# Optimization experiments

Measured on AMD Instinct MI355X. Metric: run time of the kernel, lower is better.

## Reference

```python
import math
import jax
import jax.numpy as jnp
from jax import lax

D_MODEL = 1024
BATCH = 2
SEQ = 16384
DEPTH = 4

N_NSA_HEADS = 8
N_KV_HEADS = 2
GQA_GROUP = N_NSA_HEADS // N_KV_HEADS
HEAD_DIM = 64
NSA_WIDTH = N_NSA_HEADS * HEAD_DIM
KV_WIDTH = N_KV_HEADS * HEAD_DIM
N_BRANCHES = 3
N_GATES = N_BRANCHES * N_NSA_HEADS
CMP_BLOCK = 32
CMP_STRIDE = 16
CMP_HIDDEN = 4 * HEAD_DIM
SLC_BLOCK = 64
SLC_TOPK = 16
N_LOCAL_BLOCKS = 2
WINDOW = 512
Q_BLOCK = 128
GMLP_WIDTH = D_MODEL - NSA_WIDTH
N_GMLP_GROUPS = 8
GMLP_GROUP_DIM = GMLP_WIDTH // N_GMLP_GROUPS
GMLP_CHUNK = 128
IN_WIDTH = NSA_WIDTH + 6 * KV_WIDTH + N_GATES + 2 * GMLP_WIDTH
D_FF = ((8 * D_MODEL + 3 * 256 - 1) // (3 * 256)) * 256
N_BUCKETS = 32
REL_MAX_DISTANCE = 128
RMS_EPS = 1e-6
LN_EPS = 1e-5


def rms_norm(x, g):
    xf = x.astype(jnp.float32)
    y = xf * lax.rsqrt(jnp.mean(xf * xf, axis=-1, keepdims=True) + RMS_EPS)
    return (y * g.astype(jnp.float32)).astype(x.dtype)


def layer_norm(x, g, b):
    xf = x.astype(jnp.float32)
    mu = jnp.mean(xf, axis=-1, keepdims=True)
    var = jnp.mean(jnp.square(xf - mu), axis=-1, keepdims=True)
    y = (xf - mu) * lax.rsqrt(var + LN_EPS)
    return (y * g.astype(jnp.float32) + b.astype(jnp.float32)).astype(x.dtype)


def t5_bucket(dist):
    n = jnp.maximum(dist, 0)
    max_exact = N_BUCKETS // 2
    nf = jnp.maximum(n, max_exact).astype(jnp.float32)
    large = max_exact + (jnp.log(nf / max_exact) / math.log(REL_MAX_DISTANCE / max_exact)
                         * (N_BUCKETS - max_exact)).astype(jnp.int32)
    return jnp.where(n < max_exact, n, jnp.minimum(large, N_BUCKETS - 1))


def bias_shared(table, dist):
    b = table.astype(jnp.float32)[t5_bucket(dist)]
    return b.transpose(2, 0, 1).reshape(N_KV_HEADS, GQA_GROUP, *dist.shape)


def bias_grouped(table, dist):
    tab = table.astype(jnp.float32).reshape(N_BUCKETS, N_KV_HEADS, GQA_GROUP)
    b = jax.vmap(lambda t, d: t[d], in_axes=(1, 1), out_axes=1)(tab, t5_bucket(dist))
    return b.transpose(0, 1, 4, 2, 3)


def masked_softmax(logits, mask):
    lg = jnp.where(mask, logits.astype(jnp.float32), -jnp.inf)
    m = jnp.max(lg, axis=-1, keepdims=True)
    m = jnp.where(jnp.isfinite(m), m, 0.0)
    e = jnp.where(mask, jnp.exp(lg - m), 0.0)
    return e / jnp.maximum(jnp.sum(e, axis=-1, keepdims=True), 1e-30)


def compress_tokens(t, pos_emb, w1, w2):
    B, G, S, dh = t.shape
    r = CMP_BLOCK // CMP_STRIDE
    n_chunks = S // CMP_STRIDE
    n_cmp = n_chunks - r + 1
    chunks = t.reshape(B, G, n_chunks, CMP_STRIDE, dh)
    blocks = jnp.concatenate([chunks[:, :, i:i + n_cmp] for i in range(r)], axis=3)
    blocks = (blocks + pos_emb).reshape(B, G, n_cmp, CMP_BLOCK * dh)
    return jax.nn.gelu(blocks @ w1) @ w2


gather_blocks = jax.vmap(jax.vmap(lambda blocks, ix: blocks[ix]))


def nsa_gmlp_mixer(h, w_in, cmp_pos_k, cmp_w1_k, cmp_w2_k, cmp_pos_v, cmp_w1_v, cmp_w2_v,
                   gmlp_ln_g, gmlp_ln_b, gmlp_w_s, gmlp_b_s, w_out, rel_bias):
    B, S, _ = h.shape
    G, R, dh = N_KV_HEADS, GQA_GROUP, HEAD_DIM
    proj = jnp.einsum("bsd,de->bse", h, w_in)
    sizes = [NSA_WIDTH] + [KV_WIDTH] * 6 + [N_GATES, GMLP_WIDTH]
    points = [sum(sizes[:i + 1]) for i in range(len(sizes))]
    q, k_c, v_c, k_s, v_s, k_w, v_w, gate_logits, u, v = jnp.split(proj, points, axis=-1)

    def heads_kv(t):
        return t.reshape(B, S, G, dh).transpose(0, 2, 1, 3)

    q = q.reshape(B, S, G, R, dh).transpose(0, 2, 3, 1, 4) * (HEAD_DIM ** -0.5)
    gates = jax.nn.sigmoid(gate_logits.astype(jnp.float32)).reshape(B, S, G, R, N_BRANCHES)
    gates = gates.transpose(0, 2, 3, 1, 4)

    kc = compress_tokens(heads_kv(k_c), cmp_pos_k, cmp_w1_k, cmp_w2_k)
    vc = compress_tokens(heads_kv(v_c), cmp_pos_v, cmp_w1_v, cmp_w2_v)
    n_cmp = kc.shape[2]
    cmp_start = jnp.arange(n_cmp, dtype=jnp.int32) * CMP_STRIDE
    cmp_end = cmp_start + (CMP_BLOCK - 1)

    n_slc = S // SLC_BLOCK
    ks_blocks = heads_kv(k_s).reshape(B, G, n_slc, SLC_BLOCK, dh)
    vs_blocks = heads_kv(v_s).reshape(B, G, n_slc, SLC_BLOCK, dh)
    slc_start = jnp.arange(n_slc, dtype=jnp.int32) * SLC_BLOCK
    ov = (jnp.minimum(cmp_start[:, None] + CMP_BLOCK, slc_start[None, :] + SLC_BLOCK)
          - jnp.maximum(cmp_start[:, None], slc_start[None, :]))
    overlap = jnp.maximum(ov, 0).astype(jnp.float32) / CMP_BLOCK
    k_sel = min(SLC_TOPK, n_slc)

    pad = ((0, 0), (0, 0), (WINDOW, 0), (0, 0))
    kw_pad = jnp.pad(heads_kv(k_w), pad)
    vw_pad = jnp.pad(heads_kv(v_w), pad)

    def query_block(qi):
        s0 = qi * Q_BLOCK
        tq = s0 + jnp.arange(Q_BLOCK, dtype=jnp.int32)
        qb = lax.dynamic_slice_in_dim(q, s0, Q_BLOCK, axis=3)
        gb = lax.dynamic_slice_in_dim(gates, s0, Q_BLOCK, axis=3)

        d_c = tq[:, None] - cmp_end[None, :]
        lg_c = jnp.einsum("bgrqd,bgkd->bgrqk", qb, kc).astype(jnp.float32) + bias_shared(rel_bias, d_c)
        p_c = masked_softmax(lg_c, d_c >= 0)
        o_c = jnp.einsum("bgrqk,bgkd->bgrqd", p_c.astype(vc.dtype), vc)

        imp = jnp.einsum("bgrqk,kn->bgqn", p_c, overlap)
        jq = (tq // SLC_BLOCK)[:, None]
        blk = jnp.arange(n_slc, dtype=jnp.int32)[None, :]
        forced = (blk == 0) | ((blk <= jq) & (blk > jq - N_LOCAL_BLOCKS))
        score = jnp.where(forced, jnp.inf, jnp.where(blk <= jq, imp, -jnp.inf))
        _, idx = lax.top_k(score, k_sel)
        kb = gather_blocks(ks_blocks, idx).reshape(B, G, Q_BLOCK, k_sel * SLC_BLOCK, dh)
        vb = gather_blocks(vs_blocks, idx).reshape(B, G, Q_BLOCK, k_sel * SLC_BLOCK, dh)
        key_pos = (idx[..., None] * SLC_BLOCK + jnp.arange(SLC_BLOCK, dtype=jnp.int32)
                   ).reshape(B, G, Q_BLOCK, k_sel * SLC_BLOCK)
        d_s = tq[None, None, :, None] - key_pos
        lg_s = jnp.einsum("bgrqd,bgqkd->bgrqk", qb, kb).astype(jnp.float32) + bias_grouped(rel_bias, d_s)
        p_s = masked_softmax(lg_s, (d_s >= 0)[:, :, None])
        o_s = jnp.einsum("bgrqk,bgqkd->bgrqd", p_s.astype(vb.dtype), vb)

        kwb = lax.dynamic_slice_in_dim(kw_pad, s0, WINDOW + Q_BLOCK, axis=2)
        vwb = lax.dynamic_slice_in_dim(vw_pad, s0, WINDOW + Q_BLOCK, axis=2)
        kpos = s0 - WINDOW + jnp.arange(WINDOW + Q_BLOCK, dtype=jnp.int32)
        d_w = tq[:, None] - kpos[None, :]
        mask_w = (d_w >= 0) & (d_w < WINDOW) & (kpos[None, :] >= 0)
        lg_w = jnp.einsum("bgrqd,bgkd->bgrqk", qb, kwb).astype(jnp.float32) + bias_shared(rel_bias, d_w)
        p_w = masked_softmax(lg_w, mask_w)
        o_w = jnp.einsum("bgrqk,bgkd->bgrqd", p_w.astype(vwb.dtype), vwb)

        o = gb[..., 0:1] * o_c + gb[..., 1:2] * o_s + gb[..., 2:3] * o_w
        return o.astype(h.dtype)

    o = lax.map(query_block, jnp.arange(S // Q_BLOCK, dtype=jnp.int32))
    nsa_out = o.transpose(1, 0, 4, 2, 3, 5).reshape(B, S, NSA_WIDTH)

    z_u = jax.nn.gelu(u)
    z_v = layer_norm(jax.nn.gelu(v), gmlp_ln_g, gmlp_ln_b)
    n_chunks = S // GMLP_CHUNK
    zv = z_v.reshape(B, n_chunks, GMLP_CHUNK, N_GMLP_GROUPS, GMLP_GROUP_DIM)
    causal = jnp.tril(jnp.ones((GMLP_CHUNK, GMLP_CHUNK), dtype=bool))
    w_s = jnp.where(causal, gmlp_w_s, 0.0).astype(zv.dtype)
    sv = jnp.einsum("gts,bnsgd->bntgd", w_s, zv) + gmlp_b_s.T[None, None, :, :, None]
    gm = (z_u.reshape(B, n_chunks, GMLP_CHUNK, N_GMLP_GROUPS, GMLP_GROUP_DIM) * sv).reshape(B, S, GMLP_WIDTH)

    mixed = jnp.concatenate([nsa_out, gm.astype(h.dtype)], axis=-1)
    return jnp.einsum("bse,ed->bsd", mixed, w_out)


def swiglu_ffn(h, w_gate_up, w_down):
    gate, up = jnp.split(jnp.einsum("bsd,df->bsf", h, w_gate_up), 2, axis=-1)
    return jnp.einsum("bsf,fd->bsd", jax.nn.silu(gate) * up, w_down)


def setup_inputs(seed: int = 0) -> dict:
    key = jax.random.key(seed)
    ks = jax.random.split(key, 20)
    f32 = jnp.float32
    L = DEPTH

    def nrm(k, shape, scale):
        return jax.random.normal(k, shape, f32) * scale

    def gain(k, shape):
        return 1.0 + 0.05 * jax.random.normal(k, shape, f32)

    return {
        "x": nrm(ks[0], (BATCH, SEQ, D_MODEL), 1.0),
        "rel_bias": nrm(ks[1], (N_BUCKETS, N_NSA_HEADS), 0.5),
        "norm_mix_pre": gain(ks[2], (L, D_MODEL)),
        "norm_mix_post": gain(ks[3], (L, D_MODEL)),
        "norm_ffn_pre": gain(ks[4], (L, D_MODEL)),
        "norm_ffn_post": gain(ks[5], (L, D_MODEL)),
        "w_in": nrm(ks[6], (L, D_MODEL, IN_WIDTH), D_MODEL ** -0.5),
        "cmp_pos_k": nrm(ks[7], (L, CMP_BLOCK, HEAD_DIM), 0.1),
        "cmp_w1_k": nrm(ks[8], (L, CMP_BLOCK * HEAD_DIM, CMP_HIDDEN), (CMP_BLOCK * HEAD_DIM) ** -0.5),
        "cmp_w2_k": nrm(ks[9], (L, CMP_HIDDEN, HEAD_DIM), CMP_HIDDEN ** -0.5),
        "cmp_pos_v": nrm(ks[10], (L, CMP_BLOCK, HEAD_DIM), 0.1),
        "cmp_w1_v": nrm(ks[11], (L, CMP_BLOCK * HEAD_DIM, CMP_HIDDEN), (CMP_BLOCK * HEAD_DIM) ** -0.5),
        "cmp_w2_v": nrm(ks[12], (L, CMP_HIDDEN, HEAD_DIM), CMP_HIDDEN ** -0.5),
        "gmlp_ln_g": gain(ks[13], (L, GMLP_WIDTH)),
        "gmlp_ln_b": nrm(ks[14], (L, GMLP_WIDTH), 0.02),
        "gmlp_w_s": nrm(ks[15], (L, N_GMLP_GROUPS, GMLP_CHUNK, GMLP_CHUNK), GMLP_CHUNK ** -0.5),
        "gmlp_b_s": gain(ks[16], (L, N_GMLP_GROUPS, GMLP_CHUNK)),
        "w_out": nrm(ks[17], (L, D_MODEL, D_MODEL), D_MODEL ** -0.5),
        "w_gate_up": nrm(ks[18], (L, D_MODEL, 2 * D_FF), D_MODEL ** -0.5),
        "w_down": nrm(ks[19], (L, D_FF, D_MODEL), D_FF ** -0.5),
    }


def reference(x, rel_bias, norm_mix_pre, norm_mix_post, norm_ffn_pre, norm_ffn_post, w_in,
              cmp_pos_k, cmp_w1_k, cmp_w2_k, cmp_pos_v, cmp_w1_v, cmp_w2_v,
              gmlp_ln_g, gmlp_ln_b, gmlp_w_s, gmlp_b_s, w_out, w_gate_up, w_down):
    h = x
    for l in range(DEPTH):
        mix = nsa_gmlp_mixer(rms_norm(h, norm_mix_pre[l]), w_in[l],
                             cmp_pos_k[l], cmp_w1_k[l], cmp_w2_k[l],
                             cmp_pos_v[l], cmp_w1_v[l], cmp_w2_v[l],
                             gmlp_ln_g[l], gmlp_ln_b[l], gmlp_w_s[l], gmlp_b_s[l],
                             w_out[l], rel_bias)
        h = h + rms_norm(mix, norm_mix_post[l])
        ffn = swiglu_ffn(rms_norm(h, norm_ffn_pre[l]), w_gate_up[l], w_down[l])
        h = h + rms_norm(ffn, norm_ffn_post[l])
    return h
```

## Files before the change

### kernel.hip

```cpp
#include <hip/hip_runtime.h>
#include <hip/hip_cooperative_groups.h>
#include <cstdio>
#include <cstdint>
namespace cg = cooperative_groups;

#define LAS __attribute__((address_space(3)))
typedef unsigned short bf16_t;
typedef short bf16x8 __attribute__((ext_vector_type(8)));
typedef short s16x4 __attribute__((ext_vector_type(4)));
typedef float f32x2 __attribute__((ext_vector_type(2)));
typedef float f32x4 __attribute__((ext_vector_type(4)));
typedef float f32x16 __attribute__((ext_vector_type(16)));
typedef unsigned u32x2 __attribute__((ext_vector_type(2)));
typedef unsigned u32x4 __attribute__((ext_vector_type(4)));
typedef long l64x2 __attribute__((ext_vector_type(2)));

#ifndef REP_PA
#define REP_PA 1
#endif
#ifndef REP_PB
#define REP_PB 1
#endif
#ifndef REP_PC
#define REP_PC 1
// ... 5 lines not shown
#define REP_PF 1
#endif
#ifndef REP_PG
#define REP_PG 1
#endif
#ifndef SYNC_REP
#define SYNC_REP 1
#endif
#define GSYNC() do { for (int _r = 0; _r < SYNC_REP; ++_r) xcd_barrier((unsigned*)P_ws(p), (volatile LAS unsigned*)(lds + LDS_BYTES - 64)); } while (0)
#ifndef NSA_ENABLE
#define NSA_ENABLE 1
#endif

constexpr int NB = 2, S = 16384, DM = 1024, DEPTH = 4, MT = NB * S;
constexpr int INW = 2328, NINP = 2560, DFF = 2816, NGU = 2 * DFF;
constexpr int NCMP = 1024;
constexpr float RMS_EPS = 1e-6f, LN_EPS = 1e-5f;
constexpr float LOG2E = 1.4426950408889634f;
constexpr float QSCALE = 0.125f * LOG2E;
constexpr int NWAVES = 8, NTHREADS = 512;
constexpr int LDS_BYTES = 156672;

constexpr size_t MiB = 1u << 20;
constexpr size_t WS_W = 1 * MiB, W_LAYER = 26 * MiB;
constexpr size_t W_IN = 0, W_OUT = 5 * MiB, W_GU = 7 * MiB, W_DN = 18 * MiB, W_C1K = 23 * MiB + 512 * 1024, W_C1V = 24 * MiB + 512 * 1024,
                 W_C2K = 25 * MiB + 512 * 1024, W_C2V = W_C2K + 64 * 1024, W_CBK = W_C2V + 64 * 1024, W_CBV = W_CBK + 4096;
constexpr size_t WS_AN = 105 * MiB;
constexpr size_t WS_R1 = 169 * MiB;
constexpr size_t R_Q = 0, R_ZU = 32 * MiB, R_ZV = 64 * MiB, R_KC = 96 * MiB, R_VC = 105 * MiB, R_KS = 114 * MiB, R_VST = 122 * MiB, R_KW = 130 * MiB,
                 R_VWT = 138 * MiB, R_GATES = 146 * MiB, R_HID = 150 * MiB, R_KCMP = 154 * MiB, R_VCMPT = 155 * MiB;
constexpr size_t WS_MIX = 345 * MiB;
constexpr size_t WS_HB = WS_MIX + 64 * MiB;
constexpr size_t WS_RS = 256 * 1024;
constexpr size_t WS_END = 473 * MiB;

struct Params {
    const float* in[20];
    float* out;
    unsigned char* ws;
};

typedef const __attribute__((address_space(4))) unsigned char* kargp_t;
__device__ __forceinline__ void* karg_ld(int byte_off) {
    kargp_t k = (kargp_t)__builtin_amdgcn_kernarg_segment_ptr();
    int off = byte_off; asm volatile("" : "+s"(off));
    return *(void* const __attribute__((address_space(4)))*)(k + off);
}
__device__ __forceinline__ const float* P_in(const Params&, int i) { return (const float*)karg_ld(8 * i); }
__device__ __forceinline__ float* P_out(const Params&) { return (float*)karg_ld(160); }
__device__ __forceinline__ unsigned char* P_ws(const Params&) { return (unsigned char*)karg_ld(168); }
__device__ __forceinline__ unsigned cvt_pk_bf16(float lo, float hi) { unsigned r; asm volatile("v_cvt_pk_bf16_f32 %0, %1, %2" : "=v"(r) : "v"(lo), "v"(hi)); return r; }
__device__ __forceinline__ float fast_exp2(float x) { return __builtin_amdgcn_exp2f(x); }
__device__ __forceinline__ float fast_rcp(float x) { return __builtin_amdgcn_rcpf(x); }
__device__ __forceinline__ float gelu_tanh(float x) { const float u = x + 0.044715f * x * x * x; return x * fast_rcp(1.0f + fast_exp2(-2.3022081982f * u)); }
__device__ __forceinline__ float silu_f(float x) { return x * fast_rcp(1.0f + fast_exp2(-LOG2E * x)); }
__device__ __forceinline__ float sigmoid_f(float x) { return fast_rcp(1.0f + fast_exp2(-LOG2E * x)); }
__device__ __forceinline__ float wave_sum(float v) {
#pragma unroll
    for (int o = 1; o < 64; o <<= 1) v += __shfl_xor(v, o);
    return v;
}
__device__ __forceinline__ float wave_max(float v) {
#pragma unroll
    for (int o = 1; o < 64; o <<= 1) v = fmaxf(v, __shfl_xor(v, o));
    return v;
}
// ... 7 lines not shown
    return xhalf_max(x);
}
__device__ __forceinline__ float wave_sum_fast(float x) {
    x += dpp_f<0xB1>(x); x += dpp_f<0x4E>(x); x += dpp_f<0x141>(x); x += dpp_f<0x128>(x);
    auto s = __builtin_amdgcn_permlane16_swap(__float_as_uint(x), __float_as_uint(x), false, false); x = __uint_as_float(s[0]) + __uint_as_float(s[1]);
    return xhalf_sum(x);
}
__device__ __forceinline__ float bf2f(bf16_t b) { return __uint_as_float(((unsigned)b) << 16); }
#define LAUNDER(x) asm volatile("" : "+v"(x))
#define MFMA32(a, b, c) __builtin_amdgcn_mfma_f32_32x32x16_bf16((a), (b), (c), 0, 0, 0)

namespace pg8 {
constexpr int BM = 256, BK = 64, HALF = 128, HTB = HALF * BK * 2, STAGE_BYTES = 8 * HTB, NXCD = 8, WGM = 8;
__host__ __device__ __forceinline__ int lds_byte(int r, int c) { const int st = (r >> 4) * 2 + (c >> 5), rr = r & 15, cc = c & 31, ob = rr * 64 + cc * 2; return st * 1024 + (ob ^ (((ob >> 9) & 1) << 5)); }
__host__ __device__ __forceinline__ void stage_rc(int b, int& R, int& C) { const int st = b / 1024, sb = b % 1024, swz = sb ^ (((sb >> 9) & 1) << 5); R = (st >> 1) * 16 + swz / 64; C = (st & 1) * 32 + (swz % 64) / 2; }
__host__ __device__ __forceinline__ int perm32(int rho) { const int n = rho >> 4, i = rho & 15; return 8 * (i >> 2) + 4 * n + (i & 3); }

struct Unit { int pm, pn; };
struct Gemm { const bf16_t* A; const bf16_t* Bt; int M, N, K, lda; };

struct StaticOrder {
    int nM, nN, nwg, G, c, lim;
    __device__ __forceinline__ void init(int M, int N, int G_, int c_, int reps = 1) { nM = M / BM; nN = N / BM; nwg = nM * nN; G = G_; c = c_; const int per = (c < nwg) ? (nwg - c + G - 1) / G : 0; lim = per * reps; }
    __device__ __forceinline__ bool next(int i, Unit& u) const {
        if (i >= lim) return false;
        const int per = (nwg - c + G - 1) / G; const long L = (long)(i % per) * G + c;
        int wgid = (int)L; { const int q = nwg / NXCD, r = nwg % NXCD, xcd = wgid % NXCD, off = wgid / NXCD; wgid = (xcd < r ? xcd * (q + 1) : r * (q + 1) + (xcd - r) * q) + off; }
        const int nig = WGM * nN, gid = wgid / nig, fm = gid * WGM, gsz = (nM - fm) < WGM ? (nM - fm) : WGM;
        u.pm = fm + ((wgid % nig) % gsz); u.pn = (wgid % nig) / gsz; return true;
    }
};

struct EpiF32 {
    static constexpr bool PERM = false;
    float* C; int ldc;
    __device__ __forceinline__ void operator()(const f32x4 (&acc)[2][2][4][2], const Unit& u, int wr, int wc, int fr, int fq) const {
        const int row0 = u.pm * BM + wr * 64 + fr, col0 = u.pn * BM + wc * 32 + 4 * fq;
#pragma unroll
        for (int ai = 0; ai < 2; ++ai)
#pragma unroll
            for (int m = 0; m < 4; ++m) { float* rowp = C + (size_t)(row0 + ai * HALF + m * 16) * ldc + col0;
#pragma unroll
                for (int bj = 0; bj < 2; ++bj)
#pragma unroll
                    for (int n = 0; n < 2; ++n) *(f32x4*)(rowp + bj * HALF + n * 16) = acc[ai][bj][m][n]; }
    }
};

struct EpiBf16 {
    static constexpr bool PERM = true;
    bf16_t* C; int ldc;
    __device__ __forceinline__ void operator()(const f32x4 (&acc)[2][2][4][2], const Unit& u, int wr, int wc, int fr, int fq) const {
        const int row0 = u.pm * BM + wr * 64 + fr, col0 = u.pn * BM + wc * 32 + 8 * fq;
#pragma unroll
        for (int ai = 0; ai < 2; ++ai)
#pragma unroll
            for (int m = 0; m < 4; ++m) { bf16_t* rowp = C + (size_t)(row0 + ai * HALF + m * 16) * ldc + col0;
#pragma unroll
                for (int bj = 0; bj < 2; ++bj) { const f32x4 v0 = acc[ai][bj][m][0], v1 = acc[ai][bj][m][1];
                    u32x4 w; w.x = cvt_pk_bf16(v0[0], v0[1]); w.y = cvt_pk_bf16(v0[2], v0[3]); w.z = cvt_pk_bf16(v1[0], v1[1]); w.w = cvt_pk_bf16(v1[2], v1[3]);
                    *(u32x4*)(rowp + bj * HALF) = w; } }
    }
};

struct EpiGU {
    static constexpr bool PERM = true;
    bf16_t* act; const float* rs;
    __device__ __forceinline__ void operator()(const f32x4 (&acc)[2][2][4][2], const Unit& u, int wr, int wc, int fr, int fq) const {
        const int row0 = u.pm * BM + wr * 64 + fr, col0 = u.pn * HALF + wc * 32 + 8 * fq;
        float rrv[2][4];
#pragma unroll
        for (int ai = 0; ai < 2; ++ai)
#pragma unroll
            for (int m = 0; m < 4; ++m) rrv[ai][m] = rs[row0 + ai * HALF + m * 16];
#pragma unroll
        for (int ai = 0; ai < 2; ++ai)
#pragma unroll
            for (int m = 0; m < 4; ++m) {
                const float rr = rrv[ai][m];
                const f32x4 g0 = acc[ai][0][m][0] * rr, g1 = acc[ai][0][m][1] * rr, u0 = acc[ai][1][m][0] * rr, u1 = acc[ai][1][m][1] * rr;
                u32x4 w;
                w.x = cvt_pk_bf16(silu_f(g0[0]) * u0[0], silu_f(g0[1]) * u0[1]); w.y = cvt_pk_bf16(silu_f(g0[2]) * u0[2], silu_f(g0[3]) * u0[3]);
                w.z = cvt_pk_bf16(silu_f(g1[0]) * u1[0], silu_f(g1[1]) * u1[1]); w.w = cvt_pk_bf16(silu_f(g1[2]) * u1[2], silu_f(g1[3]) * u1[3]);
                *(u32x4*)(act + (size_t)(row0 + ai * HALF + m * 16) * DFF + col0) = w;
            }
    }
};

struct EpiCmp1 {
    static constexpr bool PERM = true;
    bf16_t* hid; const float* cbias;
    __device__ __forceinline__ void operator()(const f32x4 (&acc)[2][2][4][2], const Unit& u, int wr, int wc, int fr, int fq) const {
        const int row0 = u.pm * BM + wr * 64 + fr;
#pragma unroll
        for (int bj = 0; bj < 2; ++bj) {
            const int col0 = bj * HALF + wc * 32 + 8 * fq;
            const f32x4 b0 = *(const f32x4*)(cbias + col0), b1 = *(const f32x4*)(cbias + col0 + 4);
#pragma unroll
            for (int ai = 0; ai < 2; ++ai)
#pragma unroll
                for (int m = 0; m < 4; ++m) {
                    const f32x4 v0 = acc[ai][bj][m][0] + b0, v1 = acc[ai][bj][m][1] + b1;
                    u32x4 w;
                    w.x = cvt_pk_bf16(gelu_tanh(v0[0]), gelu_tanh(v0[1])); w.y = cvt_pk_bf16(gelu_tanh(v0[2]), gelu_tanh(v0[3]));
                    w.z = cvt_pk_bf16(gelu_tanh(v1[0]), gelu_tanh(v1[1])); w.w = cvt_pk_bf16(gelu_tanh(v1[2]), gelu_tanh(v1[3]));
                    *(u32x4*)(hid + (size_t)(row0 + ai * HALF + m * 16) * 256 + col0) = w;
                }
        }
    }
};

struct EpiIn {
    static constexpr bool PERM = true;
    unsigned char* r1;
    const float* rs;
    __device__ __forceinline__ void operator()(const f32x4 (&acc)[2][2][4][2], const Unit& u, int wr, int wc, int fr, int fq) const {
        const int pn = u.pn;
        float rrv[2][4];
#pragma unroll
        for (int ai = 0; ai < 2; ++ai)
#pragma unroll
            for (int m = 0; m < 4; ++m) rrv[ai][m] = rs[u.pm * BM + ai * HALF + wr * 64 + m * 16 + fr];
#pragma unroll
        for (int ai = 0; ai < 2; ++ai)
#pragma unroll
            for (int m = 0; m < 4; ++m) {
                const int row = u.pm * BM + ai * HALF + wr * 64 + m * 16 + fr;
                const int b = row >> 14, s = row & (S - 1);
                const float rr = rrv[ai][m];
#pragma unroll
                for (int bj = 0; bj < 2; ++bj) {
                    f32x4 v0 = acc[ai][bj][m][0] * rr, v1 = acc[ai][bj][m][1] * rr;
                    const int cw = bj * HALF + wc * 32 + 8 * fq;
                    if (pn < 2) {
                        v0 = v0 * QSCALE; v1 = v1 * QSCALE;
                        u32x4 w; w.x = cvt_pk_bf16(v0[0], v0[1]); w.y = cvt_pk_bf16(v0[2], v0[3]); w.z = cvt_pk_bf16(v1[0], v1[1]); w.w = cvt_pk_bf16(v1[2], v1[3]);
                        *(u32x4*)((bf16_t*)(r1 + R_Q) + (size_t)row * 512 + pn * 256 + cw) = w;
                    } else if (pn < 5) {
                        const int g = wc >> 1, d = (wc & 1) * 32 + 8 * fq, bg = b * 2 + g;
                        if (pn == 2) {
                            bf16_t* base = (bf16_t*)(r1 + (bj == 0 ? R_KC : R_VC));
                            u32x4 w; w.x = cvt_pk_bf16(v0[0], v0[1]); w.y = cvt_pk_bf16(v0[2], v0[3]); w.z = cvt_pk_bf16(v1[0], v1[1]); w.w = cvt_pk_bf16(v1[2], v1[3]);
                            *(u32x4*)(base + ((size_t)bg * S + s) * 64 + d) = w;
                        } else if (pn == 3) {
                            if (bj == 0) {
                                v0 = v0 * 0.25f; v1 = v1 * 0.25f;
// ... 8 lines not shown
                                const int w2 = __builtin_amdgcn_cvt_pk_fp8_f32(v1[0], v1[1], 0, false), w3 = __builtin_amdgcn_cvt_pk_fp8_f32(v1[2], v1[3], 0, false);
                                dst[0] = (unsigned char)(w0 & 0xff); dst[16] = (unsigned char)((w0 >> 8) & 0xff); dst[32] = (unsigned char)(w1 & 0xff); dst[48] = (unsigned char)((w1 >> 8) & 0xff);
                                dst[64] = (unsigned char)(w2 & 0xff); dst[80] = (unsigned char)((w2 >> 8) & 0xff); dst[96] = (unsigned char)(w3 & 0xff); dst[112] = (unsigned char)((w3 >> 8) & 0xff);
                            }
                        } else if (bj == 0) {
                            bf16_t* base = (bf16_t*)(r1 + R_KW);
                            u32x4 w; w.x = cvt_pk_bf16(v0[0], v0[1]); w.y = cvt_pk_bf16(v0[2], v0[3]); w.z = cvt_pk_bf16(v1[0], v1[1]); w.w = cvt_pk_bf16(v1[2], v1[3]);
                            *(u32x4*)(base + (size_t)bg * S * 64 + (size_t)(s >> 5) * 2048 + (d >> 4) * 512 + ((d >> 3) & 1) * 256 + (s & 31) * 8) = w;
                        } else {
                            const int kk = s & 31;
                            bf16_t* dst = (bf16_t*)(r1 + R_VWT) + (size_t)bg * S * 64 + (size_t)(s >> 5) * 2048 + (d >> 5) * 1024 + (kk >> 4) * 512 + ((kk >> 2) & 1) * 256 + (d & 31) * 8 + ((kk >> 3) & 1) * 4 + (kk & 3);
                            const unsigned w0 = cvt_pk_bf16(v0[0], v0[1]), w1 = cvt_pk_bf16(v0[2], v0[3]), w2 = cvt_pk_bf16(v1[0], v1[1]), w3 = cvt_pk_bf16(v1[2], v1[3]);
                            dst[0] = (bf16_t)(w0 & 0xffff); dst[8] = (bf16_t)(w0 >> 16); dst[16] = (bf16_t)(w1 & 0xffff); dst[24] = (bf16_t)(w1 >> 16);
                            dst[32] = (bf16_t)(w2 & 0xffff); dst[40] = (bf16_t)(w2 >> 16); dst[48] = (bf16_t)(w3 & 0xffff); dst[56] = (bf16_t)(w3 >> 16);
                        }
                    } else if (pn < 9) {
                        bf16_t* base = (bf16_t*)(r1 + ((pn < 7) ? R_ZU : R_ZV)); const int ct = (pn < 7) ? (pn - 5) : (pn - 7);
                        u32x4 w;
                        w.x = cvt_pk_bf16(gelu_tanh(v0[0]), gelu_tanh(v0[1])); w.y = cvt_pk_bf16(gelu_tanh(v0[2]), gelu_tanh(v0[3]));
                        w.z = cvt_pk_bf16(gelu_tanh(v1[0]), gelu_tanh(v1[1])); w.w = cvt_pk_bf16(gelu_tanh(v1[2]), gelu_tanh(v1[3]));
                        *(u32x4*)(base + (size_t)row * 512 + ct * 256 + cw) = w;
                    } else {
                        if (bj == 0 && wc == 0 && fq < 3) {
                            float* gp = (float*)(r1 + R_GATES) + (size_t)row * 24 + 8 * fq;
                            *(f32x4*)gp = (f32x4){sigmoid_f(v0[0]), sigmoid_f(v0[1]), sigmoid_f(v0[2]), sigmoid_f(v0[3])};
                            *(f32x4*)(gp + 4) = (f32x4){sigmoid_f(v1[0]), sigmoid_f(v1[1]), sigmoid_f(v1[2]), sigmoid_f(v1[3])};
                        }
                    }
                }
            }
    }
};

template <class Epi>
__device__ __forceinline__ void gemm_phase(LAS unsigned char* lds, const Gemm g, const StaticOrder& S, const Epi& E) {
    int tid = threadIdx.x; LAUNDER(tid);
    const int wid = __builtin_amdgcn_readfirstlane(tid >> 6), lane = tid & 63, wr = wid >> 2, wc = wid & 3, fr = lane & 15, fq = lane >> 4;
    const int K = g.K, nt = K / BK, lda = g.lda;
    unsigned voffA[2], voffB[2];
#pragma unroll
    for (int i = 0; i < 2; ++i) { int R, C; stage_rc(tid * 16 + i * 8192, R, C); const int Rb = Epi::PERM ? ((R & ~31) + perm32(R & 31)) : R;
        voffA[i] = (unsigned)(R * lda + C) * 2u; voffB[i] = (unsigned)(Rb * K + C) * 2u; }
    const size_t kstep = (size_t)(BK * 2);
    const size_t hA = (size_t)HALF * lda * 2, hB = (size_t)HALF * K * 2;
    const size_t tA = 2 * hA, tB = 2 * hB;
    const unsigned ldsw = (unsigned)wid * 1024u;
    const int aoff = lds_byte(wr * 64 + fr, fq * 8), boff = lds_byte(wc * 32 + fr, fq * 8);
#define PG8_SA(b, h) (((b) * 2 + (h)) * HTB)
#define PG8_SB(b, h) ((4 + (b) * 2 + (h)) * HTB)
#define PG8_STAGE(bufoff, gbase, voff) do { _Pragma("unroll") for (int _i = 0; _i < 2; ++_i) \
        __builtin_amdgcn_global_load_lds((const unsigned*)((const char*)(gbase) + (voff)[_i]), (LAS unsigned*)(lds + (bufoff) + ldsw + _i * 8192), 16, 0, 0); } while (0)
#define PG8_LDA(dst, b, h) do { _Pragma("unroll") for (int m = 0; m < 4; ++m) _Pragma("unroll") for (int k = 0; k < 2; ++k) dst[m][k] = *(const LAS bf16x8*)(lds + PG8_SA(b, h) + aoff + m * 2048 + k * 1024); } while (0)
#define PG8_LDB(dst, b, h) do { _Pragma("unroll") for (int n = 0; n < 2; ++n) _Pragma("unroll") for (int k = 0; k < 2; ++k) dst[n][k] = *(const LAS bf16x8*)(lds + PG8_SB(b, h) + boff + n * 2048 + k * 1024); } while (0)
#define PG8_MMA(ai, bj, At, Bt) do { __builtin_amdgcn_s_setprio(1); _Pragma("unroll") for (int m = 0; m < 4; ++m) _Pragma("unroll") for (int n = 0; n < 2; ++n) _Pragma("unroll") for (int k = 0; k < 2; ++k) \
        acc[ai][bj][m][n] = __builtin_amdgcn_mfma_f32_16x16x32_bf16(Bt[n][k], At[m][k], acc[ai][bj][m][n], 0, 0, 0); __builtin_amdgcn_s_setprio(0); } while (0)
#define PG8_WAIT_V(n) asm volatile("s_waitcnt vmcnt(" #n ")" ::: "memory")
#define PG8_WAIT_L(n) asm volatile("s_waitcnt lgkmcnt(" #n ")" ::: "memory")
#define PG8_BAR __builtin_amdgcn_s_barrier()
#define PG8_SCHED __builtin_amdgcn_sched_barrier(0)
    Unit cur, nxt; int ui = 0;
    if (!S.next(0, cur)) return;
    f32x4 acc[2][2][4][2];
#pragma unroll
    for (int a = 0; a < 2; ++a)
#pragma unroll
        for (int b = 0; b < 2; ++b)
#pragma unroll
            for (int m = 0; m < 4; ++m)
#pragma unroll
                for (int n = 0; n < 2; ++n) acc[a][b][m][n] = (f32x4){0.f, 0.f, 0.f, 0.f};
    bf16x8 At[4][2], B0[2][2], B1[2][2];
    const char* cA = (const char*)g.A + (size_t)cur.pm * tA; const char* cB = (const char*)g.Bt + (size_t)cur.pn * tB;
    PG8_STAGE(PG8_SB(0, 0), cB, voffB); PG8_STAGE(PG8_SB(0, 1), cB + hB, voffB); PG8_STAGE(PG8_SA(0, 0), cA, voffA); PG8_STAGE(PG8_SA(0, 1), cA + hA, voffA);
    if (wr == 1) PG8_BAR;
    PG8_WAIT_V(2); PG8_BAR;
    PG8_STAGE(PG8_SB(1, 0), cB + kstep, voffB); PG8_STAGE(PG8_SA(1, 0), cA + kstep, voffA); PG8_STAGE(PG8_SB(1, 1), cB + hB + kstep, voffB);
    PG8_WAIT_V(6); PG8_BAR;
    for (;;) {
        const bool has_next = S.next(ui + 1, nxt);
        const char* nA = has_next ? (const char*)g.A + (size_t)nxt.pm * tA : cA; const char* nB = has_next ? (const char*)g.Bt + (size_t)nxt.pn * tB : cB;
        for (int t = 0; t < nt; t += 2) {
            const bool last = (t == nt - 2);
            const char* a1 = cA + (size_t)(t + 1) * kstep;
            const char* a2 = last ? nA : cA + (size_t)(t + 2) * kstep; const char* b2 = last ? nB : cB + (size_t)(t + 2) * kstep;
            const char* a3 = a2 + kstep; const char* b3 = b2 + kstep;
            PG8_LDB(B0, 0, 0); PG8_LDB(B1, 0, 1); PG8_SCHED; PG8_LDA(At, 0, 0); PG8_STAGE(PG8_SA(1, 1), a1 + hA, voffA);
            PG8_WAIT_V(8); PG8_WAIT_L(0); PG8_BAR; PG8_MMA(0, 0, At, B0); PG8_MMA(0, 1, At, B1); PG8_BAR; PG8_SCHED;
            PG8_LDA(At, 0, 1); PG8_STAGE(PG8_SB(0, 0), b2, voffB); PG8_STAGE(PG8_SB(0, 1), b2 + hB, voffB); PG8_STAGE(PG8_SA(0, 0), a2, voffA);
            PG8_WAIT_V(8); PG8_WAIT_L(0); PG8_BAR; PG8_MMA(1, 0, At, B0); PG8_MMA(1, 1, At, B1); PG8_BAR; PG8_SCHED;
            PG8_LDB(B0, 1, 0); PG8_LDB(B1, 1, 1); PG8_SCHED; PG8_LDA(At, 1, 0); PG8_STAGE(PG8_SA(0, 1), a2 + hA, voffA);
            PG8_WAIT_V(8); PG8_WAIT_L(0); PG8_BAR; PG8_MMA(0, 0, At, B0); PG8_MMA(0, 1, At, B1); PG8_BAR; PG8_SCHED;
            PG8_LDA(At, 1, 1); PG8_STAGE(PG8_SB(1, 0), b3, voffB); PG8_STAGE(PG8_SB(1, 1), b3 + hB, voffB); PG8_STAGE(PG8_SA(1, 0), a3, voffA);
            PG8_WAIT_V(8); PG8_WAIT_L(0); PG8_BAR; PG8_MMA(1, 0, At, B0); PG8_MMA(1, 1, At, B1); PG8_BAR; PG8_SCHED;
        }
        if (wr == 0) PG8_BAR;
        E(acc, cur, wr, wc, fr, fq);
        if (!has_next) break;
#pragma unroll
        for (int a = 0; a < 2; ++a)
#pragma unroll
            for (int b = 0; b < 2; ++b)
#pragma unroll
                for (int m = 0; m < 4; ++m)
#pragma unroll
                    for (int n = 0; n < 2; ++n) acc[a][b][m][n] = (f32x4){0.f, 0.f, 0.f, 0.f};
        cur = nxt; cA = nA; cB = nB; ++ui;
        if (wr == 1) PG8_BAR;
    }
    PG8_WAIT_V(0);
    PG8_BAR;
#undef PG8_SA
#undef PG8_SB
#undef PG8_STAGE
#undef PG8_LDA
#undef PG8_LDB
#undef PG8_MMA
#undef PG8_WAIT_V
#undef PG8_WAIT_L
#undef PG8_BAR
#undef PG8_SCHED
}
}

template <int MAP> __device__ __forceinline__ int src_col(int n) {
    if (MAP == 0) return n;
    if (MAP == 1) { if (n < 1280) return n; if (n < 2304) return n + 24; if (n < 2328) return n - 1024; return -1; }
    const int t = n >> 8, w = n & 255; return (w < 128) ? (128 * t + w) : (DFF + 128 * t + (w - 128));
}
constexpr int TP = 65;
// ... 740 lines not shown
        if (old + 1u == (gen + 1u) * nloc) {
            __builtin_amdgcn_fence(__ATOMIC_RELEASE, "agent");
            asm volatile("s_waitcnt vmcnt(0)" ::: "memory");
            const unsigned og = xb_add(&bar[XB_TOP], 1u);
            const unsigned tg = og / nx;
            if (og + 1u == (tg + 1u) * nx) xb_add(&bar[XB_TOPGEN], 1u);
            else XB_SPIN(xb_ld(&bar[XB_TOPGEN]) == tg, bar);
            __builtin_amdgcn_fence(__ATOMIC_ACQUIRE, "agent");
            xb_add(&bar[XB_XGEN(x)], 1u);
            asm volatile("s_waitcnt vmcnt(0)" ::: "memory");
        } else {
            XB_SPIN(xb_ld(&bar[XB_XGEN(x)]) == gen, bar);
            __builtin_amdgcn_fence(__ATOMIC_ACQUIRE, "agent");
            asm volatile("s_waitcnt vmcnt(0)" ::: "memory");
        }
    }
    __syncthreads();
}

__global__ void __launch_bounds__(NTHREADS, 2) fwd_megakernel(Params p) {
    extern __shared__ __attribute__((aligned(16))) unsigned char lds_raw[];
    LAS unsigned char* lds = (LAS unsigned char*)lds_raw;
    cg::grid_group grid = cg::this_grid();
#define TID_F ({ int _t = threadIdx.x; LAUNDER(_t); _t; })
#define LANE_F (TID_F & 63)
#define WAVE_F (__builtin_amdgcn_readfirstlane(TID_F >> 6))
    const int G = gridDim.x, bx = blockIdx.x;
    const int NGW = G * NWAVES;
#define GW_F (bx * NWAVES + WAVE_F)
#define FRESH_WS unsigned char* ws = P_ws(p); bf16_t* AN = (bf16_t*)(ws + WS_AN); float* MIX = (float*)(ws + WS_MIX); (void)AN; (void)MIX

    { const int tid = TID_F; if (tid < 16) ((LAS unsigned*)(lds + LDS_BYTES - 64))[tid] = 0u; }
    if (bx == 0) { unsigned* barw = (unsigned*)P_ws(p); for (int i = TID_F; i < XCD_BAR_WORDS; i += NTHREADS) barw[i] = 0u; }
    __syncthreads();
    {
        FRESH_WS;
        const int tid = TID_F, lane = tid & 63, wave = __builtin_amdgcn_readfirstlane(tid >> 6), gw = bx * NWAVES + wave;
        LAS float* scr = (LAS float*)(lds + wave * 17408);
        for (int layer = 0; layer < DEPTH; ++layer) {
            unsigned char* wl = ws + WS_W + (size_t)layer * W_LAYER;
            const int I_IN = 16 * (NINP / 64), I_OUT = 16 * 16, I_GU = 16 * (NGU / 64), I_DN = 44 * 16, I_C1 = 32 * 4, I_C2 = 4 * 1;
            const int NIT = I_IN + I_OUT + I_GU + I_DN + 2 * I_C1 + 2 * I_C2;
            for (int it = gw; it < NIT; it += NGW) {
                int r = it;
                if (r < I_IN) { transpose_item<1>(P_in(p, 6) + (size_t)layer * DM * INW, DM, INW, (bf16_t*)(wl + W_IN), NINP / 64, r, scr, lane, P_in(p, 2) + layer * DM); continue; } r -= I_IN;
                if (r < I_OUT) { transpose_item<0>(P_in(p, 17) + (size_t)layer * DM * DM, DM, DM, (bf16_t*)(wl + W_OUT), 16, r, scr, lane); continue; } r -= I_OUT;
                if (r < I_GU) { transpose_item<2>(P_in(p, 18) + (size_t)layer * DM * NGU, DM, NGU, (bf16_t*)(wl + W_GU), NGU / 64, r, scr, lane, P_in(p, 4) + layer * DM); continue; } r -= I_GU;
                if (r < I_DN) { transpose_item<0>(P_in(p, 19) + (size_t)layer * DFF * DM, DFF, DM, (bf16_t*)(wl + W_DN), 16, r, scr, lane); continue; } r -= I_DN;
                if (r < I_C1) { transpose_item<0>(P_in(p, 8) + (size_t)layer * 2048 * 256, 2048, 256, (bf16_t*)(wl + W_C1K), 4, r, scr, lane); continue; } r -= I_C1;
                if (r < I_C1) { transpose_item<0>(P_in(p, 11) + (size_t)layer * 2048 * 256, 2048, 256, (bf16_t*)(wl + W_C1V), 4, r, scr, lane); continue; } r -= I_C1;
                if (r < I_C2) { transpose_item<0>(P_in(p, 9) + (size_t)layer * 256 * 64, 256, 64, (bf16_t*)(wl + W_C2K), 1, r, scr, lane); continue; } r -= I_C2;
                transpose_item<0>(P_in(p, 12) + (size_t)layer * 256 * 64, 256, 64, (bf16_t*)(wl + W_C2V), 1, r, scr, lane);
            }
        }
        __syncthreads();
        if (bx >= G - 2 * DEPTH) {
            const int id = G - 1 - bx, layer = id >> 1, kv = id & 1;
            const float* pos = P_in(p, kv ? 10 : 7) + (size_t)layer * 2048;
            const float* w1 = P_in(p, kv ? 11 : 8) + (size_t)layer * 2048 * 256;
            LAS float* red = (LAS float*)lds;
            f32x4 acc4 = (f32x4){0.f, 0.f, 0.f, 0.f};
#pragma unroll 8
            for (int i = wave * 256; i < wave * 256 + 256; ++i) { const f32x4 w = *(const f32x4*)(w1 + (size_t)i * 256 + 4 * lane); acc4 = acc4 + w * pos[i]; }
            red[wave * 256 + 4 * lane + 0] = acc4[0]; red[wave * 256 + 4 * lane + 1] = acc4[1]; red[wave * 256 + 4 * lane + 2] = acc4[2]; red[wave * 256 + 4 * lane + 3] = acc4[3];
            __syncthreads();
            if (tid < 256) { float sum = 0.f;
// ... 49 lines not shown
                }
            } else {
                for (int ch = bx; ch < MT / 128; ch += G) gmlp_unit(p, layer, ch, lds, WAVE_F, LANE_F);
            }
        }
#endif
        GSYNC();
        {
#if NSA_ENABLE
            __syncthreads();
            for (int rep = 0; rep < REP_PC; ++rep) {
                if (G == 256) {
                    const int x = bx & 7, y = bx >> 3, bg = x >> 1, j = (x & 1) * 32 + y;
                    for (int i = 0; i < 4; ++i) {
                        const int jq = (i >> 1) * 128 + ((i & 1) ? (127 - j) : j);
                        nsa_unit(p, bg, jq, lds, WAVE_F, LANE_F, i == 0);
                    }
                } else {
                    for (int i = 0; bx + i * G < 1024; ++i) {
                        const int u = bx + i * G;
                        const int bg = u >> 8, x = u & 255;
                        const int jq = (bg & 1) ? (255 - x) : x;
                        nsa_unit(p, bg, jq, lds, WAVE_F, LANE_F, true);
                    }
                }
            }
#else
            FRESH_WS;
            bf16_t* mixed = (bf16_t*)(ws + WS_AN);
            for (int m = GW_F; m < MT; m += NGW) { u32x4* o = (u32x4*)(mixed + (size_t)m * 1024); o[LANE_F] = (u32x4){0u, 0u, 0u, 0u}; }
#endif
        }
        GSYNC();
#ifndef SKIP_PD
        {
            FRESH_WS; unsigned char* wl = ws + wloff;
            pg8::Gemm g{AN, (const bf16_t*)(wl + W_OUT), MT, DM, DM, DM};
            pg8::StaticOrder so; so.init(MT, DM, G, bx, REP_PD);
            pg8::EpiBf16 E{(bf16_t*)MIX, DM};
            pg8::gemm_phase<pg8::EpiBf16>(lds, g, so, E);
        }
#endif
        GSYNC();
        { FRESH_WS; row_pass(nullptr, (bf16_t*)(ws + WS_HB), (const bf16_t*)MIX, P_in(p, 3) + layer * DM, (float*)(ws + WS_RS), nullptr, GW_F, NGW, LANE_F); }
        GSYNC();
#ifndef SKIP_PF
        {
            FRESH_WS; unsigned char* wl = ws + wloff;
            pg8::Gemm g{(const bf16_t*)(ws + WS_HB), (const bf16_t*)(wl + W_GU), MT, NGU, DM, DM};
            pg8::StaticOrder so; so.init(MT, NGU, G, bx, REP_PF);
            pg8::EpiGU E{(bf16_t*)(ws + WS_R1), (const float*)(ws + WS_RS)};
            pg8::gemm_phase<pg8::EpiGU>(lds, g, so, E);
        }
#endif
        GSYNC();
#ifndef SKIP_PG
        {
            FRESH_WS; unsigned char* wl = ws + wloff;
            pg8::Gemm g{(const bf16_t*)(ws + WS_R1), (const bf16_t*)(wl + W_DN), MT, DM, DFF, DFF};
            pg8::StaticOrder so; so.init(MT, DM, G, bx, REP_PG);
            pg8::EpiBf16 E{(bf16_t*)MIX, DM};
            pg8::gemm_phase<pg8::EpiBf16>(lds, g, so, E);
        }
#endif
        GSYNC();
        { FRESH_WS; row_pass(nullptr, (bf16_t*)(ws + WS_HB), (const bf16_t*)MIX, P_in(p, 5) + layer * DM, (float*)(ws + WS_RS), (layer + 1 < DEPTH) ? nullptr : P_out(p), GW_F, NGW, LANE_F); }
        if (layer + 1 < DEPTH) GSYNC();
    }
}

extern "C" void kernel_launch(void* const* d_in, const int* in_sizes, int n_in, void* d_out, int out_size, void* d_ws, size_t ws_size, hipStream_t stream) {
    static int grid = 0;
    if (grid == 0) {
        if (n_in != 20 || out_size != MT * DM || ws_size < WS_END) { fprintf(stderr, "kernel_launch: unexpected shapes (n_in %d out %d ws %zu need %zu)\n", n_in, out_size, ws_size, (size_t)WS_END); grid = -1; return; }
        int dev = 0, cus = 0, per_cu = 0;
        hipGetDevice(&dev);
        hipDeviceGetAttribute(&cus, hipDeviceAttributeMultiprocessorCount, dev);
        if (hipFuncSetAttribute((const void*)fwd_megakernel, hipFuncAttributeMaxDynamicSharedMemorySize, LDS_BYTES) != hipSuccess) { fprintf(stderr, "kernel_launch: hipFuncSetAttribute failed\n"); grid = -1; return; }
        if (hipOccupancyMaxActiveBlocksPerMultiprocessor(&per_cu, (const void*)fwd_megakernel, NTHREADS, LDS_BYTES) != hipSuccess || per_cu < 1) { fprintf(stderr, "kernel_launch: occupancy query says %d\n", per_cu); per_cu = 1; }
        (void)hipGetLastError();
        grid = cus;
        if (grid > 256) grid = 256;
    }
    if (grid < 0) return;
    Params p{};
    for (int i = 0; i < 20; ++i) p.in[i] = (const float*)d_in[i];
    p.out = (float*)d_out; p.ws = (unsigned char*)d_ws;
    void* args[] = {&p};
    hipError_t e = hipLaunchCooperativeKernel((const void*)fwd_megakernel, dim3(grid), dim3(NTHREADS), args, LDS_BYTES, stream);
    if (e != hipSuccess) fprintf(stderr, "cooperative launch failed: %s (grid %d)\n", hipGetErrorString(e), grid);
}
```

Measured before the change: 6.168 ms.

## Fuse post-RMSNorm and residual into output-projection and down-projection GEMM epilogues

Result: no change. 6.064 ms (-1.7%).

```diff
diff --git a/kernel.hip b/kernel.hip
--- a/kernel.hip
+++ b/kernel.hip
@@ -61,6 +61,8 @@
 constexpr size_t WS_MIX = 345 * MiB;
 constexpr size_t WS_HB = WS_MIX + 64 * MiB;
 constexpr size_t WS_RS = 256 * 1024;
+constexpr size_t WS_XCNT = 512 * 1024;
+constexpr size_t WS_XBUF = WS_MIX;
 constexpr size_t WS_END = 473 * MiB;
 
 struct Params {
@@ -134,7 +136,7 @@
 };
 
 struct EpiF32 {
-    static constexpr bool PERM = false;
+    static constexpr bool PERM = false, FUSED = false;
     float* C; int ldc;
     __device__ __forceinline__ void operator()(const f32x4 (&acc)[2][2][4][2], const Unit& u, int wr, int wc, int fr, int fq) const {
         const int row0 = u.pm * BM + wr * 64 + fr, col0 = u.pn * BM + wc * 32 + 4 * fq;
@@ -150,7 +152,7 @@
 };
 
 struct EpiBf16 {
-    static constexpr bool PERM = true;
+    static constexpr bool PERM = true, FUSED = false;
     bf16_t* C; int ldc;
     __device__ __forceinline__ void operator()(const f32x4 (&acc)[2][2][4][2], const Unit& u, int wr, int wc, int fr, int fq) const {
         const int row0 = u.pm * BM + wr * 64 + fr, col0 = u.pn * BM + wc * 32 + 8 * fq;
@@ -166,7 +168,7 @@
 };
 
 struct EpiGU {
-    static constexpr bool PERM = true;
+    static constexpr bool PERM = true, FUSED = false;
     bf16_t* act; const float* rs;
     __device__ __forceinline__ void operator()(const f32x4 (&acc)[2][2][4][2], const Unit& u, int wr, int wc, int fr, int fq) const {
         const int row0 = u.pm * BM + wr * 64 + fr, col0 = u.pn * HALF + wc * 32 + 8 * fq;
@@ -190,7 +192,7 @@
 };
 
 struct EpiCmp1 {
-    static constexpr bool PERM = true;
+    static constexpr bool PERM = true, FUSED = false;
     bf16_t* hid; const float* cbias;
     __device__ __forceinline__ void operator()(const f32x4 (&acc)[2][2][4][2], const Unit& u, int wr, int wc, int fr, int fq) const {
         const int row0 = u.pm * BM + wr * 64 + fr;
@@ -213,7 +215,7 @@
 };
 
 struct EpiIn {
-    static constexpr bool PERM = true;
+    static constexpr bool PERM = true, FUSED = false;
     unsigned char* r1;
     const float* rs;
     __device__ __forceinline__ void operator()(const f32x4 (&acc)[2][2][4][2], const Unit& u, int wr, int wc, int fr, int fq) const {
@@ -288,6 +290,112 @@
     }
 };
 
+struct EpiNormRes {
+    static constexpr bool PERM = true, FUSED = true;
+    unsigned char* ws; const float* gpost; float* fout; int inst;
+    __device__ __forceinline__ void exchange(int e, float (&sv)[2][4], float (&rv)[2][4], const Unit& u, int wr, int wc, int fr, int fq, LAS unsigned char* lds, int wid, int lane) const {
+        LAS float* P = (LAS float*)(lds + 131072);
+        LAS float* Sx = P + 1024;
+        float* xbuf = (float*)(ws + WS_XBUF) + (size_t)e * MT * 4;
+        unsigned* cnt = (unsigned*)(ws + WS_XCNT) + ((size_t)(e * 8 + inst) * 128 + u.pm) * 16;
+#pragma unroll
+        for (int ai = 0; ai < 2; ++ai)
+#pragma unroll
+            for (int m = 0; m < 4; ++m) {
+                float v = sv[ai][m];
+                { auto t1 = __builtin_amdgcn_permlane16_swap(__float_as_uint(v), __float_as_uint(v), false, false); v = __uint_as_float(t1[0]) + __uint_as_float(t1[1]); }
+                v = xhalf_sum(v);
+                if (fq == 0) P[(ai * HALF + wr * 64 + m * 16 + fr) * 4 + wc] = v;
+            }
+        asm volatile("s_waitcnt lgkmcnt(0)" ::: "memory"); __builtin_amdgcn_s_barrier(); asm volatile("" ::: "memory");
+        const int tid = wid * 64 + lane;
+        if (tid < 256) {
+            const f32x4 pp = *(const LAS f32x4*)(P + tid * 4);
+            __hip_atomic_store(xbuf + ((size_t)u.pm * 256 + tid) * 4 + u.pn, (pp[0] + pp[1]) + (pp[2] + pp[3]), __ATOMIC_RELAXED, __HIP_MEMORY_SCOPE_AGENT);
+        }
+        asm volatile("s_waitcnt vmcnt(0)" ::: "memory");
+        if (wid < 4 && lane == 0) __hip_atomic_fetch_add(cnt, 1u, __ATOMIC_RELAXED, __HIP_MEMORY_SCOPE_AGENT);
+        if (wid == 0) {
+            unsigned sp = 0;
+            while ((unsigned)__builtin_amdgcn_readfirstlane(__hip_atomic_load(cnt, __ATOMIC_RELAXED, __HIP_MEMORY_SCOPE_AGENT)) < 16u) { __builtin_amdgcn_s_sleep(2); if (++sp > (1u << 22)) break; }
+            __builtin_amdgcn_fence(__ATOMIC_ACQUIRE, "agent");
+        }
+        asm volatile("s_waitcnt vmcnt(0) lgkmcnt(0)" ::: "memory"); __builtin_amdgcn_s_barrier(); asm volatile("" ::: "memory");
+        if (tid < 256) {
+            const float* sl = xbuf + ((size_t)u.pm * 256 + tid) * 4;
+            const float t0 = __hip_atomic_load(sl + 0, __ATOMIC_RELAXED, __HIP_MEMORY_SCOPE_AGENT), t1 = __hip_atomic_load(sl + 1, __ATOMIC_RELAXED, __HIP_MEMORY_SCOPE_AGENT);
+            const float t2 = __hip_atomic_load(sl + 2, __ATOMIC_RELAXED, __HIP_MEMORY_SCOPE_AGENT), t3 = __hip_atomic_load(sl + 3, __ATOMIC_RELAXED, __HIP_MEMORY_SCOPE_AGENT);
+            Sx[tid] = 1.0f / sqrtf(((t0 + t1) + (t2 + t3)) * (1.0f / 1024.0f) + RMS_EPS);
+        }
+        asm volatile("s_waitcnt vmcnt(0) lgkmcnt(0)" ::: "memory"); __builtin_amdgcn_s_barrier(); asm volatile("" ::: "memory");
+#pragma unroll
+        for (int ai = 0; ai < 2; ++ai)
+#pragma unroll
+            for (int m = 0; m < 4; ++m) rv[ai][m] = Sx[ai * HALF + wr * 64 + m * 16 + fr];
+    }
+    __device__ __forceinline__ void fused(f32x4 (&acc)[2][2][4][2], const Unit& u, int wr, int wc, int fr, int fq, LAS unsigned char* lds, int wid, int lane) const {
+        bf16_t* hb = (bf16_t*)(ws + WS_HB);
+        const int row0 = u.pm * BM + wr * 64 + fr, col0 = u.pn * BM + wc * 32 + 8 * fq;
+        float sv[2][4], rv[2][4];
+#pragma unroll
+        for (int ai = 0; ai < 2; ++ai)
+#pragma unroll
+            for (int m = 0; m < 4; ++m) {
+                float q = 0.f;
+#pragma unroll
+                for (int bj = 0; bj < 2; ++bj)
+#pragma unroll
+                    for (int n = 0; n < 2; ++n) { const f32x4 x = acc[ai][bj][m][n]; q += (x[0] * x[0] + x[1] * x[1]) + (x[2] * x[2] + x[3] * x[3]); }
+                sv[ai][m] = q;
+            }
+        exchange(0, sv, rv, u, wr, wc, fr, fq, lds, wid, lane);
+        float dep = 0.f;
+#pragma unroll
+        for (int ai = 0; ai < 2; ++ai)
+#pragma unroll
+            for (int m = 0; m < 4; ++m) {
+                const bf16_t* hrow = hb + (size_t)(row0 + ai * HALF + m * 16) * DM + col0;
+                asm volatile("" : "+v"(hrow) : "v"(dep));
+                const float r1 = rv[ai][m];
+                float q = 0.f;
+#pragma unroll
+                for (int bj = 0; bj < 2; ++bj) {
+                    const u32x4 hv = *(const u32x4*)(hrow + bj * HALF);
+                    const f32x4 h0 = (f32x4){__uint_as_float(hv.x << 16), __uint_as_float(hv.x & 0xffff0000u), __uint_as_float(hv.y << 16), __uint_as_float(hv.y & 0xffff0000u)};
+                    const f32x4 h1 = (f32x4){__uint_as_float(hv.z << 16), __uint_as_float(hv.z & 0xffff0000u), __uint_as_float(hv.w << 16), __uint_as_float(hv.w & 0xffff0000u)};
+                    const f32x4 gg0 = *(const f32x4*)(gpost + col0 + bj * HALF), gg1 = *(const f32x4*)(gpost + col0 + bj * HALF + 4);
+                    f32x4 x0 = h0 + acc[ai][bj][m][0] * r1 * gg0, x1 = h1 + acc[ai][bj][m][1] * r1 * gg1;
+                    acc[ai][bj][m][0] = x0; acc[ai][bj][m][1] = x1;
+                    q += ((x0[0] * x0[0] + x0[1] * x0[1]) + (x0[2] * x0[2] + x0[3] * x0[3])) + ((x1[0] * x1[0] + x1[1] * x1[1]) + (x1[2] * x1[2] + x1[3] * x1[3]));
+                }
+                sv[ai][m] = q;
+                dep = q;
+            }
+        if (fout) {
+#pragma unroll
+            for (int ai = 0; ai < 2; ++ai)
+#pragma unroll
+                for (int m = 0; m < 4; ++m) { float* orow = fout + (size_t)(row0 + ai * HALF + m * 16) * DM + col0;
+#pragma unroll
+                    for (int bj = 0; bj < 2; ++bj) { *(f32x4*)(orow + bj * HALF) = acc[ai][bj][m][0]; *(f32x4*)(orow + bj * HALF + 4) = acc[ai][bj][m][1]; } }
+            return;
+        }
+        exchange(1, sv, rv, u, wr, wc, fr, fq, lds, wid, lane);
+        float* rs = (float*)(ws + WS_RS);
+#pragma unroll
+        for (int ai = 0; ai < 2; ++ai)
+#pragma unroll
+            for (int m = 0; m < 4; ++m) {
+                bf16_t* hrow = hb + (size_t)(row0 + ai * HALF + m * 16) * DM + col0;
+#pragma unroll
+                for (int bj = 0; bj < 2; ++bj) { const f32x4 x0 = acc[ai][bj][m][0], x1 = acc[ai][bj][m][1];
+                    u32x4 w; w.x = cvt_pk_bf16(x0[0], x0[1]); w.y = cvt_pk_bf16(x0[2], x0[3]); w.z = cvt_pk_bf16(x1[0], x1[1]); w.w = cvt_pk_bf16(x1[2], x1[3]);
+                    *(u32x4*)(hrow + bj * HALF) = w; }
+                if (u.pn == 0 && wc == 0 && fq == 0) rs[row0 + ai * HALF + m * 16] = rv[ai][m];
+            }
+    }
+};
+
 template <class Epi>
 __device__ __forceinline__ void gemm_phase(LAS unsigned char* lds, const Gemm g, const StaticOrder& S, const Epi& E) {
     int tid = threadIdx.x; LAUNDER(tid);
@@ -350,7 +458,7 @@
             PG8_WAIT_V(8); PG8_WAIT_L(0); PG8_BAR; PG8_MMA(1, 0, At, B0); PG8_MMA(1, 1, At, B1); PG8_BAR; PG8_SCHED;
         }
         if (wr == 0) PG8_BAR;
-        E(acc, cur, wr, wc, fr, fq);
+        if constexpr (Epi::FUSED) E.fused(acc, cur, wr, wc, fr, fq, lds, wid, lane); else E(acc, cur, wr, wc, fr, fq);
         if (!has_next) break;
 #pragma unroll
         for (int a = 0; a < 2; ++a)
@@ -1157,6 +1265,7 @@
 
     { const int tid = TID_F; if (tid < 16) ((LAS unsigned*)(lds + LDS_BYTES - 64))[tid] = 0u; }
     if (bx == 0) { unsigned* barw = (unsigned*)P_ws(p); for (int i = TID_F; i < XCD_BAR_WORDS; i += NTHREADS) barw[i] = 0u; }
+    { const int t = TID_F; if (t < 128) ((unsigned*)(P_ws(p) + WS_XCNT))[bx * 128 + t] = 0u; }
     __syncthreads();
     {
         FRESH_WS;
@@ -1272,17 +1381,13 @@
 #endif
         }
         GSYNC();
-#ifndef SKIP_PD
         {
             FRESH_WS; unsigned char* wl = ws + wloff;
             pg8::Gemm g{AN, (const bf16_t*)(wl + W_OUT), MT, DM, DM, DM};
-            pg8::StaticOrder so; so.init(MT, DM, G, bx, REP_PD);
-            pg8::EpiBf16 E{(bf16_t*)MIX, DM};
-            pg8::gemm_phase<pg8::EpiBf16>(lds, g, so, E);
-        }
-#endif
-        GSYNC();
-        { FRESH_WS; row_pass(nullptr, (bf16_t*)(ws + WS_HB), (const bf16_t*)MIX, P_in(p, 3) + layer * DM, (float*)(ws + WS_RS), nullptr, GW_F, NGW, LANE_F); }
+            pg8::StaticOrder so; so.init(MT, DM, G, bx, 1);
+            pg8::EpiNormRes E{ws, P_in(p, 3) + layer * DM, nullptr, 2 * layer};
+            pg8::gemm_phase<pg8::EpiNormRes>(lds, g, so, E);
+        }
         GSYNC();
 #ifndef SKIP_PF
         {
@@ -1294,17 +1399,13 @@
         }
 #endif
         GSYNC();
-#ifndef SKIP_PG
         {
             FRESH_WS; unsigned char* wl = ws + wloff;
             pg8::Gemm g{(const bf16_t*)(ws + WS_R1), (const bf16_t*)(wl + W_DN), MT, DM, DFF, DFF};
-            pg8::StaticOrder so; so.init(MT, DM, G, bx, REP_PG);
-            pg8::EpiBf16 E{(bf16_t*)MIX, DM};
-            pg8::gemm_phase<pg8::EpiBf16>(lds, g, so, E);
-        }
-#endif
-        GSYNC();
-        { FRESH_WS; row_pass(nullptr, (bf16_t*)(ws + WS_HB), (const bf16_t*)MIX, P_in(p, 5) + layer * DM, (float*)(ws + WS_RS), (layer + 1 < DEPTH) ? nullptr : P_out(p), GW_F, NGW, LANE_F); }
+            pg8::StaticOrder so; so.init(MT, DM, G, bx, 1);
+            pg8::EpiNormRes E{ws, P_in(p, 5) + layer * DM, (layer + 1 < DEPTH) ? nullptr : P_out(p), 2 * layer + 1};
+            pg8::gemm_phase<pg8::EpiNormRes>(lds, g, so, E);
+        }
         if (layer + 1 < DEPTH) GSYNC();
     }
 }
```
